# Optimization experiments

Measured on AMD Instinct MI355X. Metric: run time of the kernel, lower is better.

## Reference

```python
"""Hybrid bidirectional encoder layer (Hymba-style parallel head groups).

One combined input projection feeds two token-mixer head groups that read the
same residual-stream input:
  A) grouped-query attention (8 query heads / 2 kv heads, head_dim 64) with
     per-head RMS-normalised q/k and 2-D axial rotary positions over a
     (ROWS x GRID_W) token grid, bidirectional, swept in 128-query blocks;
  B) bidirectional HGRN2 gated linear recurrence with state expansion
     (4 heads, 128x128 state per head), forget gate with learned per-layer
     lower bound, chunkwise form, forward + backward scans summed.
Each branch carries its own SiLU gate path (Mamba-style widening) from the
combined projection. Branch outputs are concatenated over head groups and
passed through one output projection. DeepNorm post-norm residual:
  x <- LayerNorm(alpha * x + sublayer(x)).

Inputs:  x (BATCH, SEQ, D_MODEL) float32 plus stacked per-layer weights.
Output:  (BATCH, SEQ, D_MODEL).
"""
import jax, jax.numpy as jnp
from jax import lax
import numpy as np

D_MODEL = 1024
BATCH = 8
SEQ = 4096
DEPTH = 1

GRID_W = 64
MIX_WIDTH = 1024
ATTN_WIDTH = 512
HEAD_DIM = 64
N_Q_HEADS = ATTN_WIDTH // HEAD_DIM
N_KV_HEADS = 2
KV_WIDTH = N_KV_HEADS * HEAD_DIM
AXIS_DIM = HEAD_DIM // 2
ROPE_THETA = 10000.0
Q_BLOCK = 128
HG_WIDTH = 512
HG_EXPAND = 128
HG_HEADS = HG_WIDTH // HG_EXPAND
HG_CHUNK = 64
RMS_EPS = 1e-6
LN_EPS = 1e-5
DEEPNORM_ALPHA = (2 * DEPTH) ** 0.25
DEEPNORM_BETA = (8 * DEPTH) ** -0.25
IN_SIZES = (ATTN_WIDTH, KV_WIDTH, KV_WIDTH, ATTN_WIDTH,
            HG_WIDTH, HG_WIDTH, HG_WIDTH, HG_WIDTH, HG_WIDTH)
IN_WIDTH = sum(IN_SIZES)


def rms_norm(x, w):
    xf = x.astype(jnp.float32)
    y = xf * lax.rsqrt(jnp.mean(xf * xf, axis=-1, keepdims=True) + RMS_EPS)
    return y * w.astype(jnp.float32)


def layer_norm(x, w, b):
    xf = x.astype(jnp.float32)
    mu = jnp.mean(xf, axis=-1, keepdims=True)
    xc = xf - mu
    var = jnp.mean(xc * xc, axis=-1, keepdims=True)
    return xc * lax.rsqrt(var + LN_EPS) * w.astype(jnp.float32) + b.astype(jnp.float32)


def axial_rope_tables(seq_len):
    rows = seq_len // GRID_W
    row = jnp.repeat(jnp.arange(rows, dtype=jnp.int32), GRID_W).astype(jnp.float32)
    col = jnp.tile(jnp.arange(GRID_W, dtype=jnp.int32), rows).astype(jnp.float32)
    inv = ROPE_THETA ** (-jnp.arange(0, AXIS_DIM, 2, dtype=jnp.float32) / AXIS_DIM)
    ang_r = row[:, None] * inv[None, :]
    ang_c = col[:, None] * inv[None, :]
    return jnp.cos(ang_r), jnp.sin(ang_r), jnp.cos(ang_c), jnp.sin(ang_c)


def _rotate(x, cos, sin):
    x1, x2 = jnp.split(x, 2, axis=-1)
    c = cos[:, None, :]
    s = sin[:, None, :]
    return jnp.concatenate([x1 * c - x2 * s, x2 * c + x1 * s], axis=-1)


def axial_rope(x, tabs):
    cos_r, sin_r, cos_c, sin_c = tabs
    x_row, x_col = jnp.split(x, 2, axis=-1)
    return jnp.concatenate([_rotate(x_row, cos_r, sin_r), _rotate(x_col, cos_c, sin_c)], axis=-1)


def block_attention(q, k, v):
    B, S = q.shape[0], q.shape[1]
    nb = S // Q_BLOCK
    G = N_Q_HEADS // N_KV_HEADS
    qb = q.reshape(B, nb, Q_BLOCK, N_KV_HEADS, G, HEAD_DIM).transpose(1, 0, 2, 3, 4, 5)
    scale = HEAD_DIM ** -0.5

    def one_block(qblk):
        s = jnp.einsum('bqhgd,bkhd->bhgqk', qblk, k).astype(jnp.float32) * scale
        p = jax.nn.softmax(s, axis=-1).astype(v.dtype)
        return jnp.einsum('bhgqk,bkhd->bqhgd', p, v)

    o = lax.map(one_block, qb)
    return o.transpose(1, 0, 2, 3, 4, 5).reshape(B, S, N_Q_HEADS * HEAD_DIM)


def hgrn2_chunk_scan(q, logf, i):
    B, T, H, K = q.shape
    V = i.shape[-1]
    N = T // HG_CHUNK
    q = q.reshape(B, N, HG_CHUNK, H, K)
    logf = logf.reshape(B, N, HG_CHUNK, H, K)
    i = i.reshape(B, N, HG_CHUNK, H, V)
    k = -jnp.expm1(logf)
    b = jnp.cumsum(logf, axis=2)
    b_last = b[:, :, -1:]
    b_mid = b[:, :, HG_CHUNK // 2:HG_CHUNK // 2 + 1]
    qm = q * jnp.exp(b - b_mid)
    km = k * jnp.exp(b_mid - b)
    A = jnp.einsum('bnthk,bnshk->bnhts', qm, km)
    tril = jnp.tril(jnp.ones((HG_CHUNK, HG_CHUNK), dtype=bool))
    A = jnp.where(tril, A, 0.0)
    o_intra = jnp.einsum('bnhts,bnshv->bnthv', A, i)
    U = jnp.einsum('bnshk,bnshv->bnhkv', k * jnp.exp(b_last - b), i)
    decay = jnp.exp(b_last[:, :, 0])

    def step(S, inp):
        d, u = inp
        return d[..., None] * S + u, S

    S0 = jnp.zeros((B, H, K, V), jnp.float32)
    _, S_prev = lax.scan(step, S0, (decay.swapaxes(0, 1), U.swapaxes(0, 1)))
    o_inter = jnp.einsum('bnthk,nbhkv->bnthv', q * jnp.exp(b), S_prev)
    return (o_intra + o_inter).reshape(B, T, H, V)


def hgrn2_bidirectional(q, i, z_fwd, z_bwd, lb):
    B, S = q.shape[0], q.shape[1]
    heads = lambda a: a.astype(jnp.float32).reshape(B, S, HG_HEADS, HG_EXPAND)
    qh = heads(jax.nn.silu(q.astype(jnp.float32))) * (HG_EXPAND ** -0.5)
    ih = heads(i)
    lbh = lb.reshape(2, HG_HEADS, HG_EXPAND)
    logf_f = jnp.log(lbh[0] + (1.0 - lbh[0]) * jax.nn.sigmoid(heads(z_fwd)))
    logf_b = jnp.log(lbh[1] + (1.0 - lbh[1]) * jax.nn.sigmoid(heads(z_bwd)))
    o_f = hgrn2_chunk_scan(qh, logf_f, ih)
    o_b = hgrn2_chunk_scan(qh[:, ::-1], logf_b[:, ::-1], ih[:, ::-1])[:, ::-1]
    return o_f + o_b


def setup_inputs(seed: int = 0) -> dict:
    key = jax.random.key(seed)
    ks = jax.random.split(key, 12)
    f32 = jnp.float32
    x = jax.random.normal(ks[0], (BATCH, SEQ, D_MODEL), f32)
    col_scale = jnp.concatenate([
        jnp.full((s,), DEEPNORM_BETA if idx in (2, 5) else 1.0, f32)
        for idx, s in enumerate(IN_SIZES)])
    w_in = jax.random.normal(ks[1], (DEPTH, D_MODEL, IN_WIDTH), f32) * (D_MODEL ** -0.5) * col_scale
    q_norm_w = 1.0 + 0.02 * jax.random.normal(ks[2], (DEPTH, HEAD_DIM), f32)
    k_norm_w = 1.0 + 0.02 * jax.random.normal(ks[3], (DEPTH, HEAD_DIM), f32)
    attn_norm_w = 1.0 + 0.02 * jax.random.normal(ks[4], (DEPTH, ATTN_WIDTH), f32)
    hg_lb_logits = 0.1 * jax.random.normal(ks[5], (2, DEPTH + 1, HG_WIDTH), f32)
    hg_norm_w = 1.0 + 0.02 * jax.random.normal(ks[6], (DEPTH, HG_EXPAND), f32)
    w_out = jax.random.normal(ks[7], (DEPTH, MIX_WIDTH, D_MODEL), f32) * (MIX_WIDTH ** -0.5) * DEEPNORM_BETA
    ln_w = 1.0 + 0.02 * jax.random.normal(ks[8], (DEPTH, D_MODEL), f32)
    ln_b = 0.02 * jax.random.normal(ks[9], (DEPTH, D_MODEL), f32)
    return {"x": x, "w_in": w_in, "q_norm_w": q_norm_w, "k_norm_w": k_norm_w,
            "attn_norm_w": attn_norm_w, "hg_lb_logits": hg_lb_logits, "hg_norm_w": hg_norm_w,
            "w_out": w_out, "ln_w": ln_w, "ln_b": ln_b}


def reference(x, w_in, q_norm_w, k_norm_w, attn_norm_w, hg_lb_logits, hg_norm_w, w_out, ln_w, ln_b):
    B, S = x.shape[0], x.shape[1]
    dt = x.dtype
    tabs = axial_rope_tables(S)
    lb_all = jnp.cumsum(jax.nn.softmax(hg_lb_logits.astype(jnp.float32), axis=1), axis=1)
    splits = [int(v) for v in np.cumsum(IN_SIZES)[:-1]]
    for l in range(DEPTH):
        proj = jnp.einsum('bsd,de->bse', x, w_in[l])
        aq, ak, av, ag, hq, hi, hff, hfb, hg = jnp.split(proj, splits, axis=-1)
        q = rms_norm(aq.reshape(B, S, N_Q_HEADS, HEAD_DIM), q_norm_w[l])
        k = rms_norm(ak.reshape(B, S, N_KV_HEADS, HEAD_DIM), k_norm_w[l])
        q = axial_rope(q, tabs).astype(dt)
        k = axial_rope(k, tabs).astype(dt)
        v = av.reshape(B, S, N_KV_HEADS, HEAD_DIM)
        attn = block_attention(q, k, v)
        attn_branch = rms_norm(attn, attn_norm_w[l]) * jax.nn.silu(ag.astype(jnp.float32))
        o = hgrn2_bidirectional(hq, hi, hff, hfb, lb_all[:, l, :])
        o = rms_norm(o, hg_norm_w[l]).reshape(B, S, HG_WIDTH)
        hg_branch = o * jax.nn.silu(hg.astype(jnp.float32))
        mix = jnp.concatenate([attn_branch, hg_branch], axis=-1).astype(dt)
        y = jnp.einsum('bse,ed->bsd', mix, w_out[l])
        x = layer_norm(DEEPNORM_ALPHA * x + y, ln_w[l], ln_b[l]).astype(dt)
    return x
```

## Files before the change

kernel.hip:

```cpp
#include <hip/hip_runtime.h>
#include <hip/hip_cooperative_groups.h>
#include <stdint.h>
#include <stdio.h>

namespace cg = cooperative_groups;

#ifndef ONE_LAUNCH
#define ONE_LAUNCH 1
#endif
#ifndef PROBE_P0
#define PROBE_P0 0
#endif
#ifndef PROBE_MIX
#define PROBE_MIX 0
#endif
#ifndef PROBE_P1
#define PROBE_P1 0
#endif
#ifndef PROBE_HG
#define PROBE_HG 0
#endif
#ifndef PROBE_AT
#define PROBE_AT 0
#endif
// ... 51 lines not shown
DI float bf2f(u16 v) { return __uint_as_float(((uint32_t)v) << 16); }
typedef __attribute__((ext_vector_type(2))) float f32x2_t;
typedef __attribute__((ext_vector_type(2))) __bf16 bf16x2_t;
DI uint32_t pack2(float a, float b) { f32x2_t v = {a, b}; bf16x2_t r = __builtin_convertvector(v, bf16x2_t); return __builtin_bit_cast(uint32_t, r); }
typedef __attribute__((ext_vector_type(2))) _Float16 f16x2_t;
DI uint32_t pack2h(float a, float b) { f16x2_t r = {(_Float16)a, (_Float16)b}; return __builtin_bit_cast(uint32_t, r); }
DI float h2f_lo(uint32_t u) { return (float)__builtin_bit_cast(f16x2_t, u)[0]; }
DI float h2f_hi(uint32_t u) { return (float)__builtin_bit_cast(f16x2_t, u)[1]; }
DI int crow(int i, int h) { return (i & 3) + 8 * (i >> 2) + 4 * h; }
DI float silu_f(float v) { return v * __builtin_amdgcn_rcpf(1.f + __expf(-v)); }

__device__ void phase0(const Params& p, char* smem, int bid, int nblk) {
  const int tid = threadIdx.x;
  {
    const size_t nvec = (size_t)MTOK * DM / 8;
    const size_t T = (size_t)nblk * 256;
    for (size_t i = (size_t)bid * 256 + tid; i < nvec; i += 4 * T) {
      float4 a[4], b[4];
#pragma unroll
      for (int u = 0; u < 4; ++u) {
        const size_t ii = i + u * T;
        if (ii < nvec) { a[u] = ((const float4*)p.x)[2 * ii]; b[u] = ((const float4*)p.x)[2 * ii + 1]; }
      }
#pragma unroll
      for (int u = 0; u < 4; ++u) {
        const size_t ii = i + u * T;
        if (ii < nvec) {
          uint4 o; o.x = pack2(a[u].x, a[u].y); o.y = pack2(a[u].z, a[u].w); o.z = pack2(b[u].x, b[u].y); o.w = pack2(b[u].z, b[u].w);
          ((uint4*)p.xb)[ii] = o;
        }
      }
    }
  }
  {
    float* t = (float*)smem;
    const int ntile_in = 16 * 60, ntile_all = ntile_in + 16 * 16;
    for (int tile = bid; tile < ntile_all; tile += nblk) {
      const float* src; u16* dst; int N, kt, nt;
      if (tile < ntile_in) { src = p.w_in; dst = p.winT; N = INW; kt = tile / 60; nt = tile % 60; }
      else { int tt = tile - ntile_in; src = p.w_out; dst = p.woutT; N = DM; kt = tt / 16; nt = tt % 16; }
      __syncthreads();
#pragma unroll
      for (int j = 0; j < 4; ++j) {
        const int kk = (tid >> 4) + 16 * j, nn = (tid & 15) * 4;
        const float4 v = *(const float4*)(src + (size_t)(kt * 64 + kk) * N + nt * 64 + nn);
        t[kk * 65 + nn] = v.x; t[kk * 65 + nn + 1] = v.y; t[kk * 65 + nn + 2] = v.z; t[kk * 65 + nn + 3] = v.w;
      }
      __syncthreads();
      const int n = tid >> 2, kc = (tid & 3) * 16;
      uint32_t o[8];
#pragma unroll
      for (int j = 0; j < 8; ++j) o[j] = pack2(t[(kc + 2 * j) * 65 + n], t[(kc + 2 * j + 1) * 65 + n]);
      uint4* d = (uint4*)(dst + (size_t)(nt * 64 + n) * 1024 + kt * 64 + kc);
      d[0] = make_uint4(o[0], o[1], o[2], o[3]);
      d[1] = make_uint4(o[4], o[5], o[6], o[7]);
    }
  }
  for (int i = bid * 256 + tid; i < 2048; i += nblk * 256) {
    if (i < 1024) {
      const int pos = i >> 4, j = i & 15;
      const float inv = powf(10000.f, -(float)(2 * j) / 32.f);
      const float ang = (float)pos * inv;
      p.rope[i] = make_float2(cosf(ang), sinf(ang));
    } else {
      const int ii = i - 1024, dir = ii >> 9, wcol = ii & 511;
      const float l0 = p.lb_logits[(dir * 2 + 0) * 512 + wcol], l1 = p.lb_logits[(dir * 2 + 1) * 512 + wcol];
      const float mx = fmaxf(l0, l1);
      const float e0 = expf(l0 - mx), e1 = expf(l1 - mx);
      p.lbv[ii] = e0 / (e0 + e1);
    }
  }
}

constexpr int GP = 72;
constexpr int EP = 136;
constexpr int EPF = 132;
constexpr int GEMM_LDS = 2 * 2 * 128 * GP * 2;

DI void gemm_issue(const u16* __restrict__ A, const u16* __restrict__ B, int n0, int m0,
                   u32x4 (&ra0)[4], u32x4 (&rb0)[4], u32x4 (&ra1)[4], u32x4 (&rb1)[4]) {
  const int tid = threadIdx.x;
  const int lc = tid & 7, lr = tid >> 3;
  const u16* gA = A + (size_t)(n0 + lr) * 1024 + lc * 8;
  const u16* gB = B + (size_t)(m0 + lr) * 1024 + lc * 8;
#pragma unroll
  for (int j = 0; j < 4; ++j) { ra0[j] = *(const u32x4*)(gA + (size_t)j * 32 * 1024); rb0[j] = *(const u32x4*)(gB + (size_t)j * 32 * 1024); }
#pragma unroll
  for (int j = 0; j < 4; ++j) { ra1[j] = *(const u32x4*)(gA + (size_t)j * 32 * 1024 + 64); rb1[j] = *(const u32x4*)(gB + (size_t)j * 32 * 1024 + 64); }
}
DI void gemm_run(const u16* __restrict__ A, const u16* __restrict__ B, int n0, int m0, char* smem, f32x16 (&acc)[2][2],
                 u32x4 (&ra0)[4], u32x4 (&rb0)[4], u32x4 (&ra1)[4], u32x4 (&rb1)[4]) {
  const int tid = threadIdx.x, lane = tid & 63, w = __builtin_amdgcn_readfirstlane(tid >> 6);
  const int wn = w & 1, wm = w >> 1;
  const int lc = tid & 7, lr = tid >> 3;
  u16* sm = (u16*)smem;
  const u16* gA = A + (size_t)(n0 + lr) * 1024 + lc * 8;
  const u16* gB = B + (size_t)(m0 + lr) * 1024 + lc * 8;
#pragma unroll
  for (int a = 0; a < 2; ++a)
#pragma unroll
    for (int b = 0; b < 2; ++b)
#pragma unroll
      for (int i = 0; i < 16; ++i) acc[a][b][i] = 0.f;
  u32x4 ra2[4], rb2[4];
#define GEMM_LOAD(RA, RB, KT) _Pragma("unroll") for (int j = 0; j < 4; ++j) { \
    RA[j] = *(const u32x4*)(gA + (size_t)j * 32 * 1024 + (KT) * 64); RB[j] = *(const u32x4*)(gB + (size_t)j * 32 * 1024 + (KT) * 64); }
#define GEMM_STORE(RA, RB, ST) _Pragma("unroll") for (int j = 0; j < 4; ++j) { \
    *(u32x4*)(sm + (((ST) * 2 + 0) * 128 + lr + 32 * j) * GP + lc * 8) = RA[j]; *(u32x4*)(sm + (((ST) * 2 + 1) * 128 + lr + 32 * j) * GP + lc * 8) = RB[j]; }
  GEMM_LOAD(ra2, rb2, 2)
  __syncthreads();
  GEMM_STORE(ra0, rb0, 0)
  __syncthreads();
  const int fr = lane & 31, fh = lane >> 5;
  const u16* fa = sm + (wn * 64 + fr) * GP + fh * 8;
  const u16* fb = sm + (128 + wm * 64 + fr) * GP + fh * 8;
#define GEMM_COMPUTE(ST)                                                                          \
  _Pragma("unroll") for (int ks = 0; ks < 4; ++ks) {                                              \
    bf16x8 af[2], bfr[2];                                                                         \
    _Pragma("unroll") for (int a = 0; a < 2; ++a) af[a] = *(const bf16x8*)(fa + ((ST) * 256 + a * 32) * GP + ks * 16);   \
    _Pragma("unroll") for (int b = 0; b < 2; ++b) bfr[b] = *(const bf16x8*)(fb + ((ST) * 256 + b * 32) * GP + ks * 16);  \
    _Pragma("unroll") for (int a = 0; a < 2; ++a)                                                 \
      _Pragma("unroll") for (int b = 0; b < 2; ++b) acc[a][b] = MFMA32(af[a], bfr[b], acc[a][b]); \
  }
#define GEMM_SUB(K, RAL, RBL, RAW, RBW)                                   \
  {                                                                       \
    if ((K) + 3 < 16) { GEMM_LOAD(RAL, RBL, (K) + 3) }                    \
    GEMM_COMPUTE((K) & 1)                                                 \
    if ((K) + 1 < 16) { GEMM_STORE(RAW, RBW, ((K) + 1) & 1) }             \
    __syncthreads();                                                      \
  }
  GEMM_SUB(0, ra0, rb0, ra1, rb1)
  GEMM_SUB(1, ra1, rb1, ra2, rb2)
  GEMM_SUB(2, ra2, rb2, ra0, rb0)
  GEMM_SUB(3, ra0, rb0, ra1, rb1)
  GEMM_SUB(4, ra1, rb1, ra2, rb2)
  GEMM_SUB(5, ra2, rb2, ra0, rb0)
  GEMM_SUB(6, ra0, rb0, ra1, rb1)
  GEMM_SUB(7, ra1, rb1, ra2, rb2)
  GEMM_SUB(8, ra2, rb2, ra0, rb0)
  GEMM_SUB(9, ra0, rb0, ra1, rb1)
  GEMM_SUB(10, ra1, rb1, ra2, rb2)
  GEMM_SUB(11, ra2, rb2, ra0, rb0)
  GEMM_SUB(12, ra0, rb0, ra1, rb1)
  GEMM_SUB(13, ra1, rb1, ra2, rb2)
  GEMM_SUB(14, ra2, rb2, ra0, rb0)
  GEMM_SUB(15, ra0, rb0, ra1, rb1)
#undef GEMM_SUB
#undef GEMM_COMPUTE
#undef GEMM_LOAD
#undef GEMM_STORE
}

struct XMap { int xcc, rank, nloc; };
__device__ void phase1(const Params& p, char* smem, int bid, int nblk, const XMap xm) {
  const int lane = threadIdx.x & 63, w = threadIdx.x >> 6;
  const int wn = w & 1, wm = w >> 1;
  const int r0 = lane & 31, h0 = lane >> 5;
  const int ntiles = xm.xcc >= 0 ? 960 : (MTOK / 128) * 30;
  const int tstep = xm.xcc >= 0 ? xm.nloc : nblk;
  const int tend = ntiles * (1 + PROBE_P1);
  auto coords = [&](int tile0, int& mt, int& nt) {
    const int tile = tile0 >= ntiles ? tile0 - ntiles : tile0;
    if (xm.xcc >= 0) {
      int ml;
      if (tile < 768) { const int g = tile >> 8, rem = tile & 255, c = rem >> 6, q = rem & 63; ml = c * 8 + (q >> 3); nt = g * 8 + (q & 7); }
      else { const int t2 = tile - 768, c = t2 / 48, q = t2 % 48; ml = c * 8 + q / 6; nt = 24 + q % 6; }
      mt = xm.xcc * 32 + ml;
    } else { mt = tile / 30; nt = tile % 30; }
  };
  int tile0 = xm.xcc >= 0 ? xm.rank : bid;
  while (tile0 < tend) {
    int mt_c, nt_c;
    coords(tile0, mt_c, nt_c);
    f32x16 acc[2][2];
    {
      u32x4 ra0[4], rb0[4], ra1[4], rb1[4];
      gemm_issue(p.winT, p.xb, nt_c * 128, mt_c * 128, ra0, rb0, ra1, rb1);
      gemm_run(p.winT, p.xb, nt_c * 128, mt_c * 128, smem, acc, ra0, rb0, ra1, rb1);
    }
    tile0 += tstep;
    {
    const int mt = mt_c, nt = nt_c;
    int r = r0, h = h0;
    asm volatile("" : "+v"(r), "+v"(h));
    u16* T = (u16*)smem;
    const int mbase = mt * 128 + wm * 64;
    if (nt <= 4) {
      const bool isq = nt < 4;
      const float* nw = isq ? p.q_norm_w : p.k_norm_w;
      const float sc = isq ? Q_PRESCALE : 1.0f;
#pragma unroll
      for (int b = 0; b < 2; ++b) {
        const int m = mbase + b * 32 + r;
        const int s = m & 4095;
        const int rp = s >> 6, cp = s & 63;
        float ss = 0.f;
#pragma unroll
        for (int a = 0; a < 2; ++a)
#pragma unroll
          for (int i = 0; i < 16; ++i) ss += acc[a][b][i] * acc[a][b][i];
        ss += __shfl_xor(ss, 32);
        const float rstd = rsqrtf(ss * (1.f / 64.f) + 1e-6f);
        u16* trow = T + (wm * 64 + b * 32 + r) * EP + wn * 64 + 4 * h;
#pragma unroll
        for (int a = 0; a < 2; ++a) {
          const int pos = a == 0 ? rp : cp;
          float y[16], o[16];
#pragma unroll
          for (int i = 0; i < 16; ++i) y[i] = acc[a][b][i] * rstd * nw[a * 32 + crow(i, h)];
#pragma unroll
          for (int i = 0; i < 8; ++i) {
            const float2 cs = p.rope[pos * 16 + crow(i, h)];
            o[i] = (y[i] * cs.x - y[i + 8] * cs.y) * sc;
            o[i + 8] = (y[i + 8] * cs.x + y[i] * cs.y) * sc;
          }
#pragma unroll
          for (int g = 0; g < 4; ++g) {
            u32x2 v; v.x = pack2(o[4 * g], o[4 * g + 1]); v.y = pack2(o[4 * g + 2], o[4 * g + 3]);
            *(u32x2*)(trow + a * 32 + 8 * g) = v;
          }
        }
      }
    } else if (nt == 5) {
#pragma unroll
      for (int b = 0; b < 2; ++b)
#pragma unroll
        for (int a = 0; a < 2; ++a)
#pragma unroll
          for (int i = 0; i < 16; ++i) T[(wn * 64 + a * 32 + crow(i, h)) * EP + wm * 64 + b * 32 + r] = f2bf(acc[a][b][i]);
    } else {
      const int gi = (nt - 6) >> 2;
      const int cb = ((nt - 6) & 3) * 128 + wn * 64;
#pragma unroll
      for (int b = 0; b < 2; ++b) {
        u16* trow = T + (wm * 64 + b * 32 + r) * EP + wn * 64 + 4 * h;
#pragma unroll
        for (int a = 0; a < 2; ++a)
#pragma unroll
          for (int g = 0; g < 4; ++g) {
            float v[4];
#pragma unroll
            for (int e = 0; e < 4; ++e) v[e] = acc[a][b][4 * g + e];
            u32x2 o;
            if (gi == 3 || gi == 4) {
              const float4 lb = *(const float4*)(p.lbv + (gi - 3) * 512 + cb + a * 32 + 8 * g + 4 * h);
              const float ox = __builtin_amdgcn_logf(lb.x + (1.f - lb.x) * __builtin_amdgcn_rcpf(1.f + __expf(-v[0])));
              const float oy = __builtin_amdgcn_logf(lb.y + (1.f - lb.y) * __builtin_amdgcn_rcpf(1.f + __expf(-v[1])));
              const float oz = __builtin_amdgcn_logf(lb.z + (1.f - lb.z) * __builtin_amdgcn_rcpf(1.f + __expf(-v[2])));
              const float ow = __builtin_amdgcn_logf(lb.w + (1.f - lb.w) * __builtin_amdgcn_rcpf(1.f + __expf(-v[3])));
              o.x = pack2h(ox, oy); o.y = pack2h(oz, ow);
            } else {
              if (gi == 0 || gi == 5) {
#pragma unroll
                for (int e = 0; e < 4; ++e) v[e] = silu_f(v[e]);
              } else if (gi == 1) {
#pragma unroll
                for (int e = 0; e < 4; ++e) v[e] = silu_f(v[e]) * HQ_SCALE;
              }
              o.x = pack2(v[0], v[1]); o.y = pack2(v[2], v[3]);
            }
            *(u32x2*)(trow + a * 32 + 8 * g) = o;
          }
      }
    }
    __syncthreads();
    {
      const int tid = threadIdx.x;
      const int ch = tid & 15, rw = tid >> 4;
      const int bi = (mt * 128) >> 12, s0 = (mt * 128) & 4095;
      u16* dbase; size_t rstride;
      if (nt < 4)       { dbase = p.q + ((size_t)(bi * 8 + nt * 2 + (ch >> 3)) * SEQ + s0) * 64 + (ch & 7) * 8; rstride = 64; }
      else if (nt == 4) { dbase = p.k + ((size_t)(bi * 2 + (ch >> 3)) * SEQ + s0) * 64 + (ch & 7) * 8; rstride = 64; }
      else if (nt == 5) { dbase = p.vT + (size_t)(bi * 2) * 64 * SEQ + s0 + ch * 8; rstride = SEQ; }
      else {
        const int gi = (nt - 6) >> 2;
        u16* gb = gi == 0 ? p.ga : gi == 1 ? p.hq : gi == 2 ? p.hi : gi == 3 ? p.lff : gi == 4 ? p.lfb : p.gh;
        dbase = gb + (size_t)(mt * 128) * 512 + ((nt - 6) & 3) * 128 + ch * 8; rstride = 512;
      }
#pragma unroll
      for (int j = 0; j < 8; ++j) {
        const int row = j * 16 + rw;
        const u32x4 v = *(const u32x4*)(T + row * EP + ch * 8);
        *(u32x4*)(dbase + (size_t)row * rstride) = v;
      }
    }
    }
  }
}

constexpr int AP = 72;
constexpr int ATT_LDS = 2 * 2 * 64 * AP * 2;
DI float fast_exp2(float x) { return __builtin_amdgcn_exp2f(x); }

__device__ void attn_item(const Params& p, char* smem, int item) {
  const int tid = threadIdx.x, lane = tid & 63, w = __builtin_amdgcn_readfirstlane(tid >> 6), r = lane & 31, h = lane >> 5;
  const int qb = item & 31, head = (item >> 5) & 7, bi = item >> 8;
  const int kvh = head >> 2;
  const int q0 = qb * 128 + w * 32;
  u16* sm = (u16*)smem;
  bf16x8 qf[4];
  {
    const u16* qp = p.q + ((size_t)(bi * 8 + head) * SEQ + q0 + r) * 64 + h * 8;
#pragma unroll
    for (int ks = 0; ks < 4; ++ks) qf[ks] = *(const bf16x8*)(qp + ks * 16);
  }
  const int lc = tid & 7, lr = tid >> 3;
  const u16* kg = p.k + (size_t)(bi * 2 + kvh) * SEQ * 64 + (size_t)lr * 64 + lc * 8;
  const u16* vg = p.vT + (size_t)(bi * 2 + kvh) * 64 * SEQ + (size_t)lr * SEQ + lc * 8;
  const int kw = lr * AP + lc * 8;
  const int vw = lr * AP + (lc >> 1) * 16 + (lc & 1) * 4;
  u32x4 rkA[2], rvA[2], rkB[2], rvB[2];
#define ATT_LOADK(RK, T) _Pragma("unroll") for (int j = 0; j < 2; ++j) RK[j] = *(const u32x4*)(kg + (size_t)((T) * 64 + j * 32) * 64);
#define ATT_LOADV(RV, T) _Pragma("unroll") for (int j = 0; j < 2; ++j) RV[j] = *(const u32x4*)(vg + (size_t)j * 32 * SEQ + (T) * 64);
#define ATT_STOREK(RK, S) _Pragma("unroll") for (int j = 0; j < 2; ++j) *(u32x4*)(sm + (S) * 64 * AP + kw + j * 32 * AP) = RK[j];
#define ATT_STOREV(RV, S) _Pragma("unroll") for (int j = 0; j < 2; ++j) { u16* vd = sm + (2 + (S)) * 64 * AP + vw + j * 32 * AP; *(u32x2*)(vd) = RV[j].xy; *(u32x2*)(vd + 8) = RV[j].zw; }
#define ATT_QK(DST, S)                                                                      \
  _Pragma("unroll") for (int kt2 = 0; kt2 < 2; ++kt2) {                                     \
    _Pragma("unroll") for (int i = 0; i < 16; ++i) DST[kt2][i] = MINIT;                     \
    _Pragma("unroll") for (int ks = 0; ks < 4; ++ks) {                                      \
      const bf16x8 kf = *(const bf16x8*)(sm + (S) * 64 * AP + (kt2 * 32 + r) * AP + ks * 16 + h * 8); \
      DST[kt2] = MFMA32(kf, qf[ks], DST[kt2]);                                              \
    }                                                                                       \
  }
  ATT_LOADK(rkA, 0) ATT_LOADV(rvA, 0)
  ATT_LOADK(rkB, 1)
  __syncthreads();
  ATT_STOREK(rkA, 0) ATT_STOREV(rvA, 0)
  ATT_STOREK(rkB, 1)
  ATT_LOADK(rkA, 2) ATT_LOADV(rvA, 1)
  __syncthreads();
  f32x16 o[2];
#pragma unroll
  for (int dt = 0; dt < 2; ++dt)
#pragma unroll
    for (int i = 0; i < 16; ++i) o[dt][i] = 0.f;
  float mrun = 0.f, lsum = 0.f;
  f32x16 sa[2], sb[2];
  { const float MINIT = 0.f; ATT_QK(sa, 0) }
  __syncthreads();
#define ATT_STEP(CUR, NXT, T, RKW, RVW, RKL, RVL)                                           \
  {                                                                                         \
    const int t_ = (T);                                                                     \
    if (t_ + 3 < 64) { ATT_LOADK(RKL, t_ + 3) }     \
    if (t_ + 2 < 64) { ATT_LOADV(RVL, t_ + 2) }                                             \
    const float mref_ = mrun;                    \
    float mx = CUR[0][0];                                                                   \
    _Pragma("unroll") for (int i = 1; i < 16; ++i) mx = fmaxf(mx, CUR[0][i]);               \
    _Pragma("unroll") for (int i = 0; i < 16; ++i) mx = fmaxf(mx, CUR[1][i]);               \
    mx = fmaxf(mx, __shfl_xor(mx, 32));                                                     \
    float shift = 0.f;                                                                      \
    if (t_ == 0 || __any(mx > 0.f)) {     \
      shift = t_ == 0 ? mx : fmaxf(mx, 0.f);                                                \
      const float al = fast_exp2(-shift);                                                   \
      lsum *= al;                                                                           \
      _Pragma("unroll") for (int dt = 0; dt < 2; ++dt)                                      \
        _Pragma("unroll") for (int i = 0; i < 16; ++i) o[dt][i] *= al;                      \
      mrun = mref_ + shift;                                                                 \
      _Pragma("unroll") for (int kt2 = 0; kt2 < 2; ++kt2)                                   \
        _Pragma("unroll") for (int i = 0; i < 16; ++i) CUR[kt2][i] -= shift;                \
    }                                                                                       \
    if (t_ + 1 < 64) { const float MINIT = -mrun; ATT_QK(NXT, (t_ + 1) & 1) }               \
    _Pragma("unroll") for (int kt2 = 0; kt2 < 2; ++kt2)                                     \
      _Pragma("unroll") for (int i = 0; i < 16; ++i) { const float e = fast_exp2(CUR[kt2][i]); CUR[kt2][i] = e; lsum += e; } \
    _Pragma("unroll") for (int s2 = 0; s2 < 4; ++s2) {                                      \
      u32x4 pk;                                                                             \
      pk.x = pack2(CUR[s2 >> 1][8 * (s2 & 1) + 0], CUR[s2 >> 1][8 * (s2 & 1) + 1]);         \
      pk.y = pack2(CUR[s2 >> 1][8 * (s2 & 1) + 2], CUR[s2 >> 1][8 * (s2 & 1) + 3]);         \
      pk.z = pack2(CUR[s2 >> 1][8 * (s2 & 1) + 4], CUR[s2 >> 1][8 * (s2 & 1) + 5]);         \
      pk.w = pack2(CUR[s2 >> 1][8 * (s2 & 1) + 6], CUR[s2 >> 1][8 * (s2 & 1) + 7]);         \
      const bf16x8 pf = __builtin_bit_cast(bf16x8, pk);                                     \
      _Pragma("unroll") for (int dt = 0; dt < 2; ++dt) {                                    \
        const bf16x8 vf = *(const bf16x8*)(sm + (2 + (t_ & 1)) * 64 * AP + (dt * 32 + r) * AP + s2 * 16 + h * 8); \
        o[dt] = MFMA32(vf, pf, o[dt]);                                                      \
      }                                                                                     \
    }                                                                                       \
    if (t_ + 2 < 64) { ATT_STOREK(RKW, t_ & 1) }                                            \
    if (t_ + 1 < 64) { ATT_STOREV(RVW, (t_ + 1) & 1) }                                      \
    __syncthreads();                                                                        \
  }
  for (int t = 0; t < 64; t += 2) {
    ATT_STEP(sa, sb, t, rkA, rvA, rkB, rvB)
    ATT_STEP(sb, sa, t + 1, rkB, rvB, rkA, rvA)
  }
#undef ATT_STEP
#undef ATT_QK
#undef ATT_LOADK
#undef ATT_LOADV
#undef ATT_STOREK
#undef ATT_STOREV
  lsum += __shfl_xor(lsum, 32);
  const float il = 1.f / lsum;
  u16* op = p.attn + ((size_t)bi * SEQ + q0 + r) * 512 + head * 64 + 4 * h;
#pragma unroll
  for (int dt = 0; dt < 2; ++dt)
#pragma unroll
    for (int g = 0; g < 4; ++g) {
      u32x2 v; v.x = pack2(o[dt][4 * g] * il, o[dt][4 * g + 1] * il); v.y = pack2(o[dt][4 * g + 2] * il, o[dt][4 * g + 3] * il);
      *(u32x2*)(op + dt * 32 + 8 * g) = v;
    }
}

constexpr int HQP = 136;
constexpr int HSP = 72;
constexpr int H_QM = 0;
constexpr int H_KM = H_QM + 64 * HQP * 2;
constexpr int H_KUT = H_KM + 64 * HQP * 2;
constexpr int H_IT = H_KUT + 128 * HSP * 2;
constexpr int H_F32 = H_IT + 128 * HSP * 2;
constexpr int HG_LDS = H_F32 + 7 * 128 * 4;

__device__ void hgrn_item(const Params& p, char* smem, int item) {
  const int tid = threadIdx.x, lane = tid & 63, w = __builtin_amdgcn_readfirstlane(tid >> 6), r = lane & 31, h = lane >> 5;
  const int dir = item & 1, hh = (item >> 1) & 3, bi = item >> 3;
  u16* QM = (u16*)(smem + H_QM);
  u16* KM = (u16*)(smem + H_KM);
  u16* AM = (u16*)(smem + H_KM);
  u16* KUT = (u16*)(smem + H_KUT);
  u16* IT = (u16*)(smem + H_IT);
  float* tot = (float*)(smem + H_F32);
  float* first2 = tot + 512;
  float* emid = tot + 640;
  float* dec = tot + 768;
  const u16* lf = dir ? p.lfb : p.lff;
  u16* og = dir ? p.ob : p.of;
  const int kp = lane;
  const int k16 = (2 * kp) & 15, grp = k16 >> 2;
  const int pk0 = ((2 * kp) & ~15) | ((grp == 1 ? 2 : grp == 2 ? 1 : grp) << 2) | ((2 * kp) & 3);
  const int tp = tid & 31, vc = (tid >> 5) * 16;
  f32x16 S[4];
#pragma unroll
  for (int a = 0; a < 4; ++a)
#pragma unroll
    for (int i = 0; i < 16; ++i) S[a][i] = 0.f;
  const size_t colb = (size_t)hh * 128;
  const unsigned olane = (unsigned)((dir ? 4 - 4 * h : 4 * h) * 1024 + (hh * 128 + w * 32 + r) * 2);
  uint32_t lgv[16], qv[16];
#define HG_LOAD(C)                                                                                   \
  {                                                                                                  \
    const int s0_ = dir ? SEQ - 64 * ((C) + 1) : 64 * (C);                                           \
// ... 349 lines not shown
        }
      }
    }
    }
  }
}

__device__ void phase4(const Params& p, int bid, int nblk) {
  const int lane = threadIdx.x & 63, w = threadIdx.x >> 6;
  const int stride = nblk * 4;
  for (int m0 = bid * 4 + w; m0 < MTOK; m0 += 4 * stride) {
    float4 v[4][4];
#pragma unroll
    for (int u = 0; u < 4; ++u) {
      const int m = m0 + u * stride;
      if (m < MTOK) {
        const float4* row = (const float4*)(p.z + (size_t)m * 1024);
#pragma unroll
        for (int j = 0; j < 4; ++j) v[u][j] = row[lane + 64 * j];
      }
    }
#pragma unroll
    for (int u = 0; u < 4; ++u) {
      const int m = m0 + u * stride;
      if (m < MTOK) {
        float4* row = (float4*)(p.out + (size_t)m * 1024);
        float s = 0.f;
#pragma unroll
        for (int j = 0; j < 4; ++j) s += v[u][j].x + v[u][j].y + v[u][j].z + v[u][j].w;
#pragma unroll
        for (int o = 32; o >= 1; o >>= 1) s += __shfl_xor(s, o);
        const float mu = s * (1.f / 1024.f);
        float q = 0.f;
#pragma unroll
        for (int j = 0; j < 4; ++j) {
          v[u][j].x -= mu; v[u][j].y -= mu; v[u][j].z -= mu; v[u][j].w -= mu;
          q += v[u][j].x * v[u][j].x + v[u][j].y * v[u][j].y + v[u][j].z * v[u][j].z + v[u][j].w * v[u][j].w;
        }
#pragma unroll
        for (int o = 32; o >= 1; o >>= 1) q += __shfl_xor(q, o);
        const float rstd = rsqrtf(q * (1.f / 1024.f) + 1e-5f);
#pragma unroll
        for (int j = 0; j < 4; ++j) {
          const float4 wv = ((const float4*)p.ln_w)[lane + 64 * j], bv = ((const float4*)p.ln_b)[lane + 64 * j];
          float4 o;
          o.x = v[u][j].x * rstd * wv.x + bv.x; o.y = v[u][j].y * rstd * wv.y + bv.y;
          o.z = v[u][j].z * rstd * wv.z + bv.z; o.w = v[u][j].w * rstd * wv.w + bv.w;
          row[lane + 64 * j] = o;
        }
      }
    }
  }
}


#define XB_TMO      128
#define XB_XCNT(j)  (256  + 64 * (j))
#define XB_XSUB(j)  (1280 + 64 * (j))
#define XB_XGEN(j)  (2304 + 64 * (j))
#define XB_TOP      3328
#define XB_TOPGEN   3392
#define XCD_BAR_WORDS 3456
#define XB_SPIN_CAP (1u << 18)
#define LAS __attribute__((address_space(3)))
DI unsigned xb_ld(unsigned* p) { return __hip_atomic_load(p, __ATOMIC_RELAXED, __HIP_MEMORY_SCOPE_AGENT); }
DI unsigned xb_add(unsigned* p, unsigned v) { return __hip_atomic_fetch_add(p, v, __ATOMIC_RELAXED, __HIP_MEMORY_SCOPE_AGENT); }
DI unsigned xb_xcc_id() { return (unsigned)__builtin_amdgcn_s_getreg((3 << 11) | 20) & 0xFu; }
#define XB_SPIN(cond, bar) do { unsigned _sp = 0; while (cond) { __builtin_amdgcn_s_sleep(1); \
    if ((++_sp & 255u) == 0u) { if (xb_ld(&(bar)[XB_TMO])) break; if (_sp > XB_SPIN_CAP) { atomicAdd(&(bar)[XB_TMO], 1u); break; } } } } while (0)
struct XcdBarrier { unsigned* bar; unsigned x; volatile LAS unsigned* st; };
DI XcdBarrier xcd_barrier_post(unsigned* bar, volatile LAS unsigned* st, unsigned& rank) {
  XcdBarrier b; b.bar = bar; b.x = xb_xcc_id(); b.st = st;
  rank = 0u;
  if (threadIdx.x == 0) rank = xb_add(&bar[XB_XCNT(b.x)], 1u);
  return b;
}
DI void xcd_barrier_complete(unsigned* bar, unsigned x, unsigned& nloc, unsigned& nx) {
  const unsigned G = gridDim.x * gridDim.y * gridDim.z;
  unsigned sum, cnt, mine, sp = 0u;
  for (;;) {
    sum = 0u; cnt = 0u; mine = 0u;
#pragma unroll
    for (unsigned j = 0; j < 16; ++j) { const unsigned c = xb_ld(&bar[XB_XCNT(j)]); sum += c; cnt += (c > 0u) ? 1u : 0u; mine = (j == x) ? c : mine; }
    if (sum == G) break;
    __builtin_amdgcn_s_sleep(1);
    if ((++sp & 255u) == 0u) { if (xb_ld(&bar[XB_TMO])) break; if (sp > XB_SPIN_CAP) { atomicAdd(&bar[XB_TMO], 1u); break; } }
  }
  nloc = mine > 0u ? mine : 1u; nx = cnt > 0u ? cnt : 1u;
}
DI void xcd_barrier(const XcdBarrier& b) {
  asm volatile("s_waitcnt vmcnt(0)" ::: "memory");
  __syncthreads();
  if (threadIdx.x == 0) {
    unsigned* bar = b.bar;
    __builtin_amdgcn_s_waitcnt(0);
    unsigned nloc = b.st[0], nx = b.st[1];
    if (nloc == 0u) { xcd_barrier_complete(bar, b.x, nloc, nx); b.st[0] = nloc; b.st[1] = nx; }
    const unsigned old = xb_add(&bar[XB_XSUB(b.x)], 1u);
    const unsigned gen = old / nloc;
    if (old + 1u == (gen + 1u) * nloc) {
      __builtin_amdgcn_fence(__ATOMIC_RELEASE, "agent");
      asm volatile("s_waitcnt vmcnt(0)" ::: "memory");
      const unsigned og = xb_add(&bar[XB_TOP], 1u);
      const unsigned tg = og / nx;
      if (og + 1u == (tg + 1u) * nx) xb_add(&bar[XB_TOPGEN], 1u);
      else XB_SPIN(xb_ld(&bar[XB_TOPGEN]) == tg, bar);
      __builtin_amdgcn_fence(__ATOMIC_ACQUIRE, "agent");
      xb_add(&bar[XB_XGEN(b.x)], 1u);
      asm volatile("s_waitcnt vmcnt(0)" ::: "memory");
    } else {
      XB_SPIN(xb_ld(&bar[XB_XGEN(b.x)]) == gen, bar);
      __builtin_amdgcn_fence(__ATOMIC_ACQUIRE, "agent");
      asm volatile("s_waitcnt vmcnt(0)" ::: "memory");
    }
  }
  __syncthreads();
}

constexpr int MEGA_LDS = HG_LDS > GEMM_LDS ? HG_LDS : GEMM_LDS;
__global__ void __launch_bounds__(256, 2) mega_kernel(Params p) {
  __shared__ __attribute__((aligned(16))) char smem[MEGA_LDS];
  __shared__ uint4 xb_words;
  __shared__ int s_item;
  __shared__ int s_xm[4];
  cg::grid_group grid = cg::this_grid();
  const int bid = blockIdx.x, nblk = gridDim.x;
  if (threadIdx.x == 0) xb_words = make_uint4(0u, 0u, 0u, 0u);
  __syncthreads();
  unsigned my_rank;
  XcdBarrier xb = xcd_barrier_post(p.bar, (volatile LAS unsigned*)&xb_words, my_rank);
  if (p.out == nullptr) grid.sync();
  phase0(p, smem, bid, nblk);
#if PROBE_P0
  phase0(p, smem, bid, nblk);
#endif
  xcd_barrier(xb);
  if (threadIdx.x == 0) {
    unsigned sum = 0;
#pragma unroll
    for (int j = 0; j < 8; ++j) sum += xb_ld(&p.bar[XB_XCNT(j)]);
    const bool ok = sum == (unsigned)nblk && xb.x < 8u && xb_words.y == 8u;
    s_xm[0] = ok ? (int)xb.x : -1; s_xm[1] = (int)my_rank; s_xm[2] = (int)xb_words.x;
  }
  __syncthreads();
  XMap xm; xm.xcc = s_xm[0]; xm.rank = s_xm[1]; xm.nloc = s_xm[2];
  phase1(p, smem, bid, nblk, xm);
  xcd_barrier(xb);
  for (int it = bid; it < 64; it += nblk) hgrn_item(p, smem, it);
  for (;;) {
    __syncthreads();
    if (threadIdx.x == 0) s_item = atomicAdd(p.ctr, 1);
    __syncthreads();
    const int it = __builtin_amdgcn_readfirstlane(s_item);
    if (it >= 2048 * (1 + PROBE_AT)) break;
    attn_item(p, smem, it & 2047);
  }
  xcd_barrier(xb);
  phase_mix(p, bid, nblk);
#if PROBE_MIX
  phase_mix(p, bid, nblk);
#endif
  xcd_barrier(xb);
  phase3(p, smem, bid, nblk, xm);
  xcd_barrier(xb);
  phase4(p, bid, nblk);
}

__global__ __launch_bounds__(256) void k_phase0(Params p) { __shared__ __attribute__((aligned(16))) char smem[64 * 65 * 4]; phase0(p, smem, blockIdx.x, gridDim.x); }
__global__ __launch_bounds__(256) void k_phase1(Params p) { __shared__ __attribute__((aligned(16))) char smem[GEMM_LDS]; XMap xm; xm.xcc = -1; xm.rank = 0; xm.nloc = 1; phase1(p, smem, blockIdx.x, gridDim.x, xm); }
__global__ __launch_bounds__(256) void k_attn(Params p) { __shared__ __attribute__((aligned(16))) char smem[ATT_LDS]; for (int it = blockIdx.x; it < 2048; it += gridDim.x) attn_item(p, smem, it); }
__global__ __launch_bounds__(256) void k_hgrn(Params p) { __shared__ __attribute__((aligned(16))) char smem[HG_LDS]; for (int it = blockIdx.x; it < 64; it += gridDim.x) hgrn_item(p, smem, it); }
__global__ __launch_bounds__(256) void k_mix(Params p) { phase_mix(p, blockIdx.x, gridDim.x); }
__global__ __launch_bounds__(256) void k_phase3(Params p) { __shared__ __attribute__((aligned(16))) char smem[GEMM_LDS]; XMap xm; xm.xcc = -1; xm.rank = 0; xm.nloc = 1; phase3(p, smem, blockIdx.x, gridDim.x, xm); }
__global__ __launch_bounds__(256) void k_phase4(Params p) { phase4(p, blockIdx.x, gridDim.x); }

extern "C" void kernel_launch(void* const* d_in, const int* in_sizes, int n_in, void* d_out, int out_size, void* d_ws, size_t ws_size,
                              hipStream_t stream) {
  Params p{};
  p.x = (const float*)d_in[0]; p.w_in = (const float*)d_in[1]; p.q_norm_w = (const float*)d_in[2]; p.k_norm_w = (const float*)d_in[3];
  p.attn_norm_w = (const float*)d_in[4]; p.lb_logits = (const float*)d_in[5]; p.hg_norm_w = (const float*)d_in[6];
  p.w_out = (const float*)d_in[7]; p.ln_w = (const float*)d_in[8]; p.ln_b = (const float*)d_in[9];
  p.out = (float*)d_out;
  char* ws = (char*)d_ws;
  size_t off = 0;
  auto take = [&](size_t bytes) { char* r = ws + off; off += (bytes + 255) & ~(size_t)255; return r; };
  p.xb = (u16*)take((size_t)MTOK * 1024 * 2);
  p.winT = (u16*)take((size_t)INW * 1024 * 2);
  p.woutT = (u16*)take((size_t)1024 * 1024 * 2);
  p.rope = (float2*)take(1024 * 8);
  p.lbv = (float*)take(1024 * 4);
  p.q = (u16*)take((size_t)MTOK * 512 * 2);
  p.k = (u16*)take((size_t)MTOK * 128 * 2);
  p.vT = (u16*)take((size_t)MTOK * 128 * 2);
  p.ga = (u16*)take((size_t)MTOK * 512 * 2);
  p.hq = (u16*)take((size_t)MTOK * 512 * 2);
  p.hi = (u16*)take((size_t)MTOK * 512 * 2);
  p.lff = (u16*)take((size_t)MTOK * 512 * 4);
  p.lfb = (u16*)take((size_t)MTOK * 512 * 4);
  p.gh = (u16*)take((size_t)MTOK * 512 * 2);
  p.attn = (u16*)take((size_t)MTOK * 512 * 2);
  p.of = (u16*)take((size_t)MTOK * 512 * 2);
  p.ob = (u16*)take((size_t)MTOK * 512 * 2);
  p.ctr = (int*)take(256);
  p.bar = (unsigned*)take(XCD_BAR_WORDS * 4);
  p.mix = p.hq;
  p.z = (float*)p.lff;
  if (off > ws_size) { fprintf(stderr, "workspace too small: need %zu have %zu\n", off, ws_size); return; }
#if ONE_LAUNCH
  static int grid_blocks = 0;
  if (!grid_blocks) {
    int dev = 0, cus = 0, per_cu = 0;
    hipGetDevice(&dev);
    hipDeviceGetAttribute(&cus, hipDeviceAttributeMultiprocessorCount, dev);
    hipOccupancyMaxActiveBlocksPerMultiprocessor(&per_cu, mega_kernel, 256, 0);
    if (per_cu > 2) per_cu = 2;
    grid_blocks = cus * per_cu;
    if (grid_blocks < 64) fprintf(stderr, "grid too small: %d\n", grid_blocks);
  }
  hipMemsetAsync(p.ctr, 0, 256 + ((XCD_BAR_WORDS * 4 + 255) & ~255), stream);
  void* args[] = {&p};
  hipError_t e = hipLaunchCooperativeKernel((void*)mega_kernel, dim3(grid_blocks), dim3(256), args, 0, stream);
  if (e != hipSuccess) fprintf(stderr, "cooperative launch failed: %s (grid %d)\n", hipGetErrorString(e), grid_blocks);
#else
  k_phase0<<<1024, 256, 0, stream>>>(p);
  k_phase1<<<512, 256, 0, stream>>>(p);
  k_attn<<<2048, 256, 0, stream>>>(p);
  k_hgrn<<<64, 256, 0, stream>>>(p);
  k_mix<<<2048, 256, 0, stream>>>(p);
  k_phase3<<<512, 256, 0, stream>>>(p);
  k_phase4<<<2048, 256, 0, stream>>>(p);
#endif
}
```

Measured before the change: 1.097 ms.

## Defer gate projection tiles into the attention work queue to overlap with attention

The input-projection phase now computes only the q/k/v columns and the HGRN input columns needed before the next barrier (22 of 30 column tiles per row block). The remaining gate-path column tiles (attention gate and HGRN output gate) are appended to the dynamic attention work queue as extra items. This shortens the pre-barrier GEMM phase and fills attention tail imbalance with independent GEMM work. It adds more dynamic-queue items and changes the non-cooperative attention kernel's shared memory size to the GEMM size.

```diff
diff --git a/kernel.hip b/kernel.hip
--- a/kernel.hip
+++ b/kernel.hip
@@ -227,35 +227,17 @@
 }
 
 struct XMap { int xcc, rank, nloc; };
-__device__ void phase1(const Params& p, char* smem, int bid, int nblk, const XMap xm) {
+__device__ __forceinline__ void p1_tile(const Params& p, char* smem, const int mt, const int nt) {
   const int lane = threadIdx.x & 63, w = threadIdx.x >> 6;
   const int wn = w & 1, wm = w >> 1;
   const int r0 = lane & 31, h0 = lane >> 5;
-  const int ntiles = xm.xcc >= 0 ? 960 : (MTOK / 128) * 30;
-  const int tstep = xm.xcc >= 0 ? xm.nloc : nblk;
-  const int tend = ntiles * (1 + PROBE_P1);
-  auto coords = [&](int tile0, int& mt, int& nt) {
-    const int tile = tile0 >= ntiles ? tile0 - ntiles : tile0;
-    if (xm.xcc >= 0) {
-      int ml;
-      if (tile < 768) { const int g = tile >> 8, rem = tile & 255, c = rem >> 6, q = rem & 63; ml = c * 8 + (q >> 3); nt = g * 8 + (q & 7); }
-      else { const int t2 = tile - 768, c = t2 / 48, q = t2 % 48; ml = c * 8 + q / 6; nt = 24 + q % 6; }
-      mt = xm.xcc * 32 + ml;
-    } else { mt = tile / 30; nt = tile % 30; }
-  };
-  int tile0 = xm.xcc >= 0 ? xm.rank : bid;
-  while (tile0 < tend) {
-    int mt_c, nt_c;
-    coords(tile0, mt_c, nt_c);
     f32x16 acc[2][2];
     {
       u32x4 ra0[4], rb0[4], ra1[4], rb1[4];
-      gemm_issue(p.winT, p.xb, nt_c * 128, mt_c * 128, ra0, rb0, ra1, rb1);
-      gemm_run(p.winT, p.xb, nt_c * 128, mt_c * 128, smem, acc, ra0, rb0, ra1, rb1);
-    }
-    tile0 += tstep;
+      gemm_issue(p.winT, p.xb, nt * 128, mt * 128, ra0, rb0, ra1, rb1);
+      gemm_run(p.winT, p.xb, nt * 128, mt * 128, smem, acc, ra0, rb0, ra1, rb1);
+    }
     {
-    const int mt = mt_c, nt = nt_c;
     int r = r0, h = h0;
     asm volatile("" : "+v"(r), "+v"(h));
     u16* T = (u16*)smem;
@@ -360,6 +342,21 @@
       }
     }
     }
+}
+
+__device__ void phase1(const Params& p, char* smem, int bid, int nblk, const XMap xm) {
+  const int ntiles = xm.xcc >= 0 ? 704 : (MTOK / 128) * 22;
+  const int tstep = xm.xcc >= 0 ? xm.nloc : nblk;
+  for (int tile = xm.xcc >= 0 ? xm.rank : bid; tile < ntiles; tile += tstep) {
+    int mt, j;
+    if (xm.xcc >= 0) {
+      int ml;
+      if (tile < 512) { const int g = tile >> 8, rem = tile & 255, c = rem >> 6, q = rem & 63; ml = c * 8 + (q >> 3); j = g * 8 + (q & 7); }
+      else { const int t2 = tile - 512, c = t2 / 48, q = t2 % 48; ml = c * 8 + q / 6; j = 16 + q % 6; }
+      mt = xm.xcc * 32 + ml;
+    } else { mt = tile / 22; j = tile % 22; }
+    const int nt = j < 6 ? j : j + 4;
+    p1_tile(p, smem, mt, nt);
   }
 }
 
@@ -1015,8 +1012,9 @@
     if (threadIdx.x == 0) s_item = atomicAdd(p.ctr, 1);
     __syncthreads();
     const int it = __builtin_amdgcn_readfirstlane(s_item);
-    if (it >= 2048 * (1 + PROBE_AT)) break;
-    attn_item(p, smem, it & 2047);
+    if (it >= 4096) break;
+    if (it < 2048) attn_item(p, smem, it);
+    else { const int g = it - 2048, jj = g & 7; p1_tile(p, smem, g >> 3, jj < 4 ? 6 + jj : 22 + jj); }
   }
   xcd_barrier(xb);
   phase_mix(p, bid, nblk);
@@ -1031,7 +1029,7 @@
 
 __global__ __launch_bounds__(256) void k_phase0(Params p) { __shared__ __attribute__((aligned(16))) char smem[64 * 65 * 4]; phase0(p, smem, blockIdx.x, gridDim.x); }
 __global__ __launch_bounds__(256) void k_phase1(Params p) { __shared__ __attribute__((aligned(16))) char smem[GEMM_LDS]; XMap xm; xm.xcc = -1; xm.rank = 0; xm.nloc = 1; phase1(p, smem, blockIdx.x, gridDim.x, xm); }
-__global__ __launch_bounds__(256) void k_attn(Params p) { __shared__ __attribute__((aligned(16))) char smem[ATT_LDS]; for (int it = blockIdx.x; it < 2048; it += gridDim.x) attn_item(p, smem, it); }
+__global__ __launch_bounds__(256) void k_attn(Params p) { __shared__ __attribute__((aligned(16))) char smem[GEMM_LDS]; for (int it = blockIdx.x; it < 4096; it += gridDim.x) { if (it < 2048) attn_item(p, smem, it); else { const int g = it - 2048, jj = g & 7; p1_tile(p, smem, g >> 3, jj < 4 ? 6 + jj : 22 + jj); } } }
 __global__ __launch_bounds__(256) void k_hgrn(Params p) { __shared__ __attribute__((aligned(16))) char smem[HG_LDS]; for (int it = blockIdx.x; it < 64; it += gridDim.x) hgrn_item(p, smem, it); }
 __global__ __launch_bounds__(256) void k_mix(Params p) { phase_mix(p, blockIdx.x, gridDim.x); }
 __global__ __launch_bounds__(256) void k_phase3(Params p) { __shared__ __attribute__((aligned(16))) char smem[GEMM_LDS]; XMap xm; xm.xcc = -1; xm.rank = 0; xm.nloc = 1; phase3(p, smem, blockIdx.x, gridDim.x, xm); }
```

Measured after the change: 1.086 ms. About the same (-1.0%).
